# Kernel tuning notes

Measured on AMD Instinct MI355X. Metric: run time of the kernel, lower is better.

Reference implementation:

```python
import jax, jax.numpy as jnp
from jax import lax
import numpy as np

D_MODEL = 2048
BATCH = 4
SEQ = 8192
DEPTH = 4
DEC_BATCH = 8
DEC_SEQ = 32
PAST_LEN = 1024

CHUNK = 64
CONV_DIM = D_MODEL // 4
CONV_WIDTH = 3
ATT_HEAD_DIM = 128
ATT_DIM = D_MODEL // 2
ATT_HEADS = ATT_DIM // ATT_HEAD_DIM
BAND_CHUNKS = 8
BAND_PAST = BAND_CHUNKS * CHUNK
BAND_LEN = BAND_PAST + CHUNK
MAX_REL = 128
ML_HEAD_DIM = 128
ML_DIM = D_MODEL // 4
ML_HEADS = ML_DIM // ML_HEAD_DIM
D_FF = 4 * D_MODEL
EPS = 1e-6
NEG_INF = -1e30
IN_SPLITS = (CONV_DIM, CONV_DIM, CONV_DIM, ATT_DIM, ATT_DIM, ATT_DIM, ML_DIM, ML_DIM, ML_DIM, ML_DIM, ML_HEADS, ML_HEADS)
IN_DIM = sum(IN_SPLITS)


def rmsnorm(x, g):
    xf = x.astype(jnp.float32)
    y = xf * lax.rsqrt(jnp.mean(xf * xf, axis=-1, keepdims=True) + EPS)
    return (y * g.astype(jnp.float32)).astype(x.dtype)


def split_proj(proj):
    idx = [int(i) for i in np.cumsum(IN_SPLITS)[:-1]]
    return jnp.split(proj, idx, axis=-1)


def short_conv(xa, gate_b, gate_c, conv_w, buf):
    u = gate_c * xa
    u_ext = jnp.concatenate([buf.astype(u.dtype), u], axis=1)
    L = u.shape[1]
    y = sum(conv_w[j] * u_ext[:, j:j + L] for j in range(CONV_WIDTH))
    return gate_b * y, u_ext[:, -(CONV_WIDTH - 1):]


def band_attention(q, k, v, q_pos, k_pos, k_valid, rel_bias):
    s = jnp.einsum('bqhd,bkhd->bhqk', q, k).astype(jnp.float32) * (ATT_HEAD_DIM ** -0.5)
    rel = jnp.clip(q_pos[:, None] - k_pos[None, :], -MAX_REL, MAX_REL) + MAX_REL
    s = s + rel_bias.astype(jnp.float32)[:, rel][None]
    s = jnp.where(k_valid[None, None, None, :], s, NEG_INF)
    p = jax.nn.softmax(s, axis=-1)
    return jnp.einsum('bhqk,bkhd->bqhd', p.astype(v.dtype), v)


def prompt_attention(q, k, v, rel_bias):
    B, L = q.shape[0], q.shape[1]
    nc = L // CHUNK
    pad = ((0, 0), (BAND_PAST, 0), (0, 0), (0, 0))
    kp = jnp.pad(k, pad)
    vp = jnp.pad(v, pad)

    def one_chunk(c):
        start = c * CHUNK
        qc = lax.dynamic_slice_in_dim(q, start, CHUNK, axis=1)
        kb = lax.dynamic_slice_in_dim(kp, start, BAND_LEN, axis=1)
        vb = lax.dynamic_slice_in_dim(vp, start, BAND_LEN, axis=1)
        q_pos = start + jnp.arange(CHUNK)
        k_pos = start - BAND_PAST + jnp.arange(BAND_LEN)
        return band_attention(qc, kb, vb, q_pos, k_pos, k_pos >= 0, rel_bias)

    out = lax.map(one_chunk, jnp.arange(nc))
    return out.transpose(1, 0, 2, 3, 4).reshape(B, L, ATT_HEADS, ATT_HEAD_DIM)


def mlstm_chunk(state, q, k, v, log_i, log_f):
    c0, n0, m0 = state
    L = q.shape[2]
    b = jnp.cumsum(log_f, axis=-1)
    causal = jnp.tril(jnp.ones((L, L), dtype=bool))
    d = jnp.where(causal, b[..., :, None] - b[..., None, :] + log_i[..., None, :], -jnp.inf)
    inter = b + m0[..., None]
    m = jnp.maximum(inter, jnp.max(d, axis=-1))
    w_intra = jnp.exp(d - m[..., None])
    w_inter = jnp.exp(inter - m)
    s = jnp.einsum('bhtd,bhsd->bhts', q, k) * w_intra
    num = w_inter[..., None] * jnp.einsum('bhtd,bhde->bhte', q, c0) + jnp.einsum('bhts,bhse->bhte', s, v)
    den = w_inter * jnp.einsum('bhtd,bhd->bht', q, n0) + jnp.sum(s, axis=-1)
    h = num / jnp.maximum(jnp.abs(den), jnp.exp(-m))[..., None]
    b_last = b[..., -1]
    g = b_last[..., None] - b + log_i
    m_new = jnp.maximum(b_last + m0, jnp.max(g, axis=-1))
    w_state = jnp.exp(g - m_new[..., None])
    decay = jnp.exp(b_last + m0 - m_new)
    kw = k * w_state[..., None]
    c_new = decay[..., None, None] * c0 + jnp.einsum('bhsd,bhse->bhde', kw, v)
    n_new = decay[..., None] * n0 + jnp.sum(kw, axis=2)
    return (c_new, n_new, m_new), h


def mlstm_prompt(q, k, v, li, lf):
    B, L = q.shape[0], q.shape[1]
    nc = L // CHUNK

    def to_chunks4(a):
        return a.reshape(B, nc, CHUNK, ML_HEADS, ML_HEAD_DIM).transpose(1, 0, 3, 2, 4)

    def to_chunks3(a):
        return a.reshape(B, nc, CHUNK, ML_HEADS).transpose(1, 0, 3, 2)

    init = (jnp.zeros((B, ML_HEADS, ML_HEAD_DIM, ML_HEAD_DIM), jnp.float32),
            jnp.zeros((B, ML_HEADS, ML_HEAD_DIM), jnp.float32),
            jnp.zeros((B, ML_HEADS), jnp.float32))

    def step(carry, xs):
        return mlstm_chunk(carry, *xs)

    xs = (to_chunks4(q), to_chunks4(k), to_chunks4(v), to_chunks3(li), to_chunks3(lf))
    final, h = lax.scan(step, init, xs)
    h = h.transpose(1, 0, 3, 2, 4).reshape(B, L, ML_HEADS, ML_HEAD_DIM)
    return h, final


def mlstm_sample(q, k, v, li, lf, state):
    st = tuple(a.astype(jnp.float32) for a in state)
    new_state, h = mlstm_chunk(st, q.transpose(0, 2, 1, 3), k.transpose(0, 2, 1, 3), v.transpose(0, 2, 1, 3),
                               li.transpose(0, 2, 1), lf.transpose(0, 2, 1))
    return h.transpose(0, 2, 1, 3), new_state


def trunk_layer(x, conv_buf, past_k, past_v, ml_state, norm_mix_g, w_in, conv_w, q_norm_g, k_norm_g, rel_bias,
                b_igate, b_fgate, mlstm_norm_g, w_out, norm_mlp_g, w_up, w_down):
    B, L, _ = x.shape
    h = rmsnorm(x, norm_mix_g)
    xa, gb, gc, q, k, v, mq, mk, mv, mo, ig, fg = split_proj(h @ w_in)
    ya, conv_new = short_conv(xa, gb, gc, conv_w, conv_buf)
    q = rmsnorm(q.reshape(B, L, ATT_HEADS, ATT_HEAD_DIM), q_norm_g)
    k = rmsnorm(k.reshape(B, L, ATT_HEADS, ATT_HEAD_DIM), k_norm_g)
    v = v.reshape(B, L, ATT_HEADS, ATT_HEAD_DIM)
    if past_k is None:
        att = prompt_attention(q, k, v, rel_bias)
        keep = min(BAND_PAST, L)
        k_rows, v_rows = k[:, L - keep:], v[:, L - keep:]
    else:
        lc = past_k.shape[1]
        kb = jnp.concatenate([past_k.astype(k.dtype), k], axis=1)
        vb = jnp.concatenate([past_v.astype(v.dtype), v], axis=1)
        k_pos = jnp.arange(-lc, L)
        att = band_attention(q, kb, vb, jnp.arange(L), k_pos, jnp.ones((lc + L,), dtype=bool), rel_bias)
        k_rows, v_rows = k, v
    mq = mq.reshape(B, L, ML_HEADS, ML_HEAD_DIM).astype(jnp.float32)
    mk = mk.reshape(B, L, ML_HEADS, ML_HEAD_DIM).astype(jnp.float32) * (ML_HEAD_DIM ** -0.5)
    mv = mv.reshape(B, L, ML_HEADS, ML_HEAD_DIM).astype(jnp.float32)
    li = (ig + b_igate).astype(jnp.float32)
    lf = jax.nn.log_sigmoid((fg + b_fgate).astype(jnp.float32))
    if ml_state is None:
        h_ml, ml_new = mlstm_prompt(mq, mk, mv, li, lf)
    else:
        h_ml, ml_new = mlstm_sample(mq, mk, mv, li, lf, ml_state)
    yc = rmsnorm(h_ml, mlstm_norm_g.reshape(ML_HEADS, ML_HEAD_DIM)).astype(x.dtype)
    yc = yc * jax.nn.sigmoid(mo).reshape(B, L, ML_HEADS, ML_HEAD_DIM)
    mixed = jnp.concatenate([ya, att.reshape(B, L, ATT_DIM), yc.reshape(B, L, ML_DIM)], axis=-1)
    x = x + mixed @ w_out
    h2 = rmsnorm(x, norm_mlp_g)
    x = x + jnp.square(jax.nn.relu(h2 @ w_up)) @ w_down
    return x, conv_new, k_rows, v_rows, ml_new


def setup_inputs(seed: int = 0) -> dict:
    key = jax.random.key(seed)
    ks = jax.random.split(key, 24)

    def nrm(k, shape, scale):
        return jax.random.normal(k, shape, jnp.float32) * scale

    att_rows = min(BAND_PAST, PAST_LEN)
    return {
        "x_prompt": nrm(ks[0], (BATCH, SEQ, D_MODEL), 1.0),
        "x_sample": nrm(ks[1], (DEC_BATCH, DEC_SEQ, D_MODEL), 1.0),
        "cache_att_k": nrm(ks[2], (DEPTH, DEC_BATCH, att_rows, ATT_HEADS, ATT_HEAD_DIM), 1.0),
        "cache_att_v": nrm(ks[3], (DEPTH, DEC_BATCH, att_rows, ATT_HEADS, ATT_HEAD_DIM), 1.0),
        "state_conv": nrm(ks[4], (DEPTH, DEC_BATCH, CONV_WIDTH - 1, CONV_DIM), 1.0),
        "state_mlstm_c": nrm(ks[5], (DEPTH, DEC_BATCH, ML_HEADS, ML_HEAD_DIM, ML_HEAD_DIM), 0.5),
        "state_mlstm_n": nrm(ks[6], (DEPTH, DEC_BATCH, ML_HEADS, ML_HEAD_DIM), 0.5),
        "state_mlstm_m": nrm(ks[7], (DEPTH, DEC_BATCH, ML_HEADS), 1.0),
        "norm_mix_g": 1.0 + nrm(ks[8], (DEPTH, D_MODEL), 0.05),
        "w_in": nrm(ks[9], (DEPTH, D_MODEL, IN_DIM), D_MODEL ** -0.5),
        "conv_w": nrm(ks[10], (DEPTH, CONV_WIDTH, CONV_DIM), CONV_WIDTH ** -0.5),
        "q_norm_g": 1.0 + nrm(ks[11], (DEPTH, ATT_HEAD_DIM), 0.05),
        "k_norm_g": 1.0 + nrm(ks[12], (DEPTH, ATT_HEAD_DIM), 0.05),
        "rel_bias": nrm(ks[13], (DEPTH, ATT_HEADS, 2 * MAX_REL + 1), 0.2),
        "b_igate": nrm(ks[14], (DEPTH, ML_HEADS), 0.1),
        "b_fgate": jnp.linspace(3.0, 6.0, ML_HEADS, dtype=jnp.float32)[None, :] + nrm(ks[15], (DEPTH, ML_HEADS), 0.1),
        "mlstm_norm_g": 1.0 + nrm(ks[16], (DEPTH, ML_DIM), 0.05),
        "w_out": nrm(ks[17], (DEPTH, D_MODEL, D_MODEL), D_MODEL ** -0.5),
        "norm_mlp_g": 1.0 + nrm(ks[18], (DEPTH, D_MODEL), 0.05),
        "w_up": nrm(ks[19], (DEPTH, D_MODEL, D_FF), D_MODEL ** -0.5),
        "w_down": nrm(ks[20], (DEPTH, D_FF, D_MODEL), D_FF ** -0.5),
    }


def reference(x_prompt, x_sample, cache_att_k, cache_att_v, state_conv, state_mlstm_c, state_mlstm_n, state_mlstm_m,
              norm_mix_g, w_in, conv_w, q_norm_g, k_norm_g, rel_bias, b_igate, b_fgate, mlstm_norm_g, w_out,
              norm_mlp_g, w_up, w_down):
    yp, ys = x_prompt, x_sample
    pc, pk, pv, pcc, pn, pm = [], [], [], [], [], []
    sc, sk, sv, scc, sn, sm = [], [], [], [], [], []
    for l in range(DEPTH):
        params = (norm_mix_g[l], w_in[l], conv_w[l], q_norm_g[l], k_norm_g[l], rel_bias[l], b_igate[l], b_fgate[l],
                  mlstm_norm_g[l], w_out[l], norm_mlp_g[l], w_up[l], w_down[l])
        zero_buf = jnp.zeros((yp.shape[0], CONV_WIDTH - 1, CONV_DIM), yp.dtype)
        yp, cb, kr, vr, (c_, n_, m_) = trunk_layer(yp, zero_buf, None, None, None, *params)
        pc.append(cb); pk.append(kr); pv.append(vr); pcc.append(c_); pn.append(n_); pm.append(m_)
        ys, cb, kr, vr, (c_, n_, m_) = trunk_layer(ys, state_conv[l], cache_att_k[l], cache_att_v[l],
                                                   (state_mlstm_c[l], state_mlstm_n[l], state_mlstm_m[l]), *params)
        sc.append(cb); sk.append(kr); sv.append(vr); scc.append(c_); sn.append(n_); sm.append(m_)
    p_conv, p_k, p_v = jnp.stack(pc), jnp.stack(pk), jnp.stack(pv)
    p_c, p_n, p_m = jnp.stack(pcc), jnp.stack(pn), jnp.stack(pm)
    s_conv, s_k, s_v = jnp.stack(sc), jnp.stack(sk), jnp.stack(sv)
    s_c, s_n, s_m = jnp.stack(scc), jnp.stack(sn), jnp.stack(sm)
    return (yp, ys, p_conv, p_k, p_v, p_c, p_n, p_m, s_conv, s_k, s_v, s_c, s_n, s_m)
```

## Files before the change

### kernel.hip

```cpp
#include <hip/hip_runtime.h>
#include <cstdio>
#include <cstdint>

#ifndef MK_PER_PHASE
#define MK_PER_PHASE 0
#endif

#ifndef PH_EN
#define PH_EN 0x3ff
#endif
#ifndef PE_EN
#define PE_EN 0xf
#endif
#ifndef WGM_B
#define WGM_B 4
#endif
#ifndef WGM_F
#define WGM_F 4
#endif
#ifndef WGM_H
#define WGM_H 4
#endif
#ifndef WGM_I
#define WGM_I 4
// ... 11 lines not shown
typedef float f32x16 __attribute__((ext_vector_type(16)));
typedef unsigned u32x2 __attribute__((ext_vector_type(2)));
typedef unsigned u32x4 __attribute__((ext_vector_type(4)));

constexpr int D = 2048, NB = 4, SEQ = 8192, DEPTH = 4, SBATCH = 8, SSEQ = 32;
constexpr int MP = NB * SEQ, MS = SBATCH * SSEQ, MR = MP + MS;
constexpr int NH = 8, HD = 128, MH = 4;
constexpr int NPROJ = 6656, IN_DIM = 6664, FF = 8192;
constexpr int C_XA = 0, C_GB = 512, C_GC = 1024, C_Q = 1536, C_K = 2560, C_V = 3584, C_MQ = 4608, C_MK = 5120, C_MV = 5632, C_MO = 6144;
constexpr int KEEP = 512;
constexpr int SKV_ROWS = 640;
constexpr float EPS = 1e-6f;
constexpr float LOG2E = 1.4426950408889634f;
constexpr int NGRP = SEQ / 256;

constexpr size_t O_YP = 0, O_YS = O_YP + (size_t)MP * D, O_PCONV = O_YS + (size_t)MS * D, O_PK = O_PCONV + (size_t)DEPTH * NB * 2 * 512,
                 O_PV = O_PK + (size_t)DEPTH * NB * KEEP * 1024, O_PC = O_PV + (size_t)DEPTH * NB * KEEP * 1024, O_PN = O_PC + (size_t)DEPTH * NB * MH * HD * HD,
                 O_PM = O_PN + (size_t)DEPTH * NB * MH * HD, O_SCONV = O_PM + (size_t)DEPTH * NB * MH, O_SK = O_SCONV + (size_t)DEPTH * SBATCH * 2 * 512,
                 O_SV = O_SK + (size_t)DEPTH * SBATCH * SSEQ * 1024, O_SC = O_SV + (size_t)DEPTH * SBATCH * SSEQ * 1024, O_SN = O_SC + (size_t)DEPTH * SBATCH * MH * HD * HD,
                 O_SM = O_SN + (size_t)DEPTH * SBATCH * MH * HD, O_END = O_SM + (size_t)DEPTH * SBATCH * MH;

constexpr size_t al256(size_t x) { return (x + 255) / 256 * 256; }
constexpr size_t WS_CTL = 0, CTL_BYTES = 1u << 20;
constexpr size_t WS_WIN = CTL_BYTES;
constexpr size_t WS_WOUT = WS_WIN + (size_t)NPROJ * D * 2;
constexpr size_t WS_WUP = WS_WOUT + (size_t)D * D * 2;
constexpr size_t WS_WDN = WS_WUP + (size_t)FF * D * 2;
constexpr size_t WS_H = WS_WDN + (size_t)D * FF * 2;
constexpr size_t WS_XB = WS_H + (size_t)MR * D * 2;
constexpr size_t WS_BIG = WS_XB + (size_t)MR * D * 2;
constexpr size_t BIG_BYTES = (size_t)MR * FF * 2;
constexpr size_t WS_CLOC = WS_BIG + al256((size_t)MR * NPROJ * 2);
constexpr size_t WS_C0 = WS_CLOC + (size_t)16 * NGRP * HD * HD * 4;
constexpr size_t WS_NLOC = WS_C0 + (size_t)16 * NGRP * HD * HD * 2;
constexpr size_t WS_N0 = WS_NLOC + (size_t)16 * NGRP * HD * 4;
constexpr size_t WS_MSC = WS_N0 + (size_t)16 * NGRP * HD * 4;
constexpr size_t WS_MIX_END = WS_MSC + (size_t)16 * NGRP * 4 * 4;
static_assert(WS_MIX_END <= WS_BIG + BIG_BYTES, "mLSTM scratch fits in the free top of BIG");
constexpr size_t WS_GATE = WS_BIG + BIG_BYTES;
constexpr size_t SKV_IMG = (size_t)SBATCH * SKV_ROWS * 1024 * 2;
constexpr size_t WS_SK = WS_GATE + (size_t)MR * 8 * 4;
constexpr size_t WS_SV = WS_SK + 2 * SKV_IMG;
constexpr size_t WS_RSTD = WS_SV + 2 * SKV_IMG;
constexpr size_t WS_END = WS_RSTD + (size_t)MR * 4;
static_assert(WS_END <= 1235000000ull, "workspace budget");

constexpr int RING_BYTES = 131072;
constexpr int MISC_OFF = RING_BYTES;
constexpr int SCR_OFF = MISC_OFF + 256;
constexpr int LDS_BYTES = 147456;
constexpr int NWAVES = 8, NTHREADS = 512;
// ... 440 lines not shown
struct Ctx {
    LAS unsigned char* lds; int tid, lane, wave, G, vcu;
};
constexpr int NPH_LAYER = 9, NPHASES = DEPTH * NPH_LAYER;
__device__ __forceinline__ int hw_tid(int wave) { int ln; asm volatile("v_mbcnt_lo_u32_b32 %0, -1, 0\n\tv_mbcnt_hi_u32_b32 %0, -1, %0" : "=v"(ln)); return wave * 64 + ln; }
__device__ __forceinline__ Ctx relaunder(const Ctx& c) { Ctx d = c; const int t = hw_tid(c.wave); d.tid = t; d.lane = t & 63; return d; }

__device__ __forceinline__ void transpose_item(const float* W, int K, int ldn, int nblk, bf16* WT, LAS float* scr, int item, int lane, const float* gain = nullptr) {
    const int kb = item / nblk, nb = item % nblk, k0 = 64 * kb, n0 = 32 * nb;
    const int c = lane & 7;
    f32x4 g0 = (f32x4){1.f, 1.f, 1.f, 1.f}, g1 = g0;
    if (gain) { g0 = *(const f32x4*)(gain + k0 + 8 * c); g1 = *(const f32x4*)(gain + k0 + 8 * c + 4); }
#pragma unroll 8
    for (int i = 0; i < 32; ++i) { const int kk = 2 * i + (lane >> 5); scr[kk * 33 + (lane & 31)] = W[(size_t)(k0 + kk) * ldn + n0 + (lane & 31)]; }
    LDS_WAIT(); asm volatile("" ::: "memory");
#pragma unroll
    for (int j = 0; j < 4; ++j) { const int n = (lane >> 3) + 8 * j; const LAS float* s = scr + (8 * c) * 33 + n;
        u32x4 o; o.x = cvtpk(s[0 * 33] * g0[0], s[1 * 33] * g0[1]); o.y = cvtpk(s[2 * 33] * g0[2], s[3 * 33] * g0[3]); o.z = cvtpk(s[4 * 33] * g1[0], s[5 * 33] * g1[1]); o.w = cvtpk(s[6 * 33] * g1[2], s[7 * 33] * g1[3]);
        *(GAS u32x4*)(WT + (size_t)(n0 + n) * K + k0 + 8 * c) = o; }
    LDS_WAIT(); asm volatile("" ::: "memory");
}
__device__ __forceinline__ void convert_weights(const Args& a, const Ctx& c, int l) {
    LAS float* scr = (LAS float*)(c.lds + c.wave * 16384);
    const int gw = c.vcu * NWAVES + c.wave, NGW = c.G * NWAVES;
    constexpr int I_IN = (D / 64) * (NPROJ / 32), I_OUT = (D / 64) * (D / 32), I_UP = (D / 64) * (FF / 32), I_DN = (FF / 64) * (D / 32), I_L = I_IN + I_OUT + I_UP + I_DN;
    for (int it = gw; it < I_L; it += NGW) {
        int r = it;
        if (r < I_IN) { transpose_item(a.w_in + (size_t)l * D * IN_DIM, D, IN_DIM, NPROJ / 32, (bf16*)(a.ws + WS_WIN), scr, r, c.lane, a.norm_mix_g + (size_t)l * D); continue; } r -= I_IN;
        if (r < I_OUT) { transpose_item(a.w_out + (size_t)l * D * D, D, D, D / 32, (bf16*)(a.ws + WS_WOUT), scr, r, c.lane); continue; } r -= I_OUT;
        if (r < I_UP) { transpose_item(a.w_up + (size_t)l * D * FF, D, FF, FF / 32, (bf16*)(a.ws + WS_WUP), scr, r, c.lane, a.norm_mlp_g + (size_t)l * D); continue; } r -= I_UP;
        transpose_item(a.w_down + (size_t)l * FF * D, FF, D, D / 32, (bf16*)(a.ws + WS_WDN), scr, r, c.lane);
    }
}

__device__ __forceinline__ void build_kv_image(const Args& a, int w, int nw, int tid, int l) {
    bf16* SK = (bf16*)(a.ws + WS_SK + (size_t)(l & 1) * SKV_IMG); bf16* SV = (bf16*)(a.ws + WS_SV + (size_t)(l & 1) * SKV_IMG);
    const unsigned gt = (unsigned)w * NTHREADS + tid, NT = (unsigned)nw * NTHREADS;
    constexpr unsigned NCH = (unsigned)SBATCH * 512 * 1024 / 8;
    for (unsigned i = gt; i < 2 * NCH; i += NT) {
        const bool isv = i >= NCH; const unsigned j = isv ? i - NCH : i; const unsigned e = j * 8; const unsigned b = e / (512 * 1024); const unsigned rem = e % (512 * 1024);
        const float* src = (isv ? a.cache_v : a.cache_k) + ((size_t)(l * SBATCH + b) * 512 * 1024) + rem;
        const f32x4 x0 = *(const f32x4*)src, x1 = *(const f32x4*)(src + 4);
        u32x4 w4; w4.x = cvtpk(x0.x, x0.y); w4.y = cvtpk(x0.z, x0.w); w4.z = cvtpk(x1.x, x1.y); w4.w = cvtpk(x1.z, x1.w);
        *(u32x4*)((isv ? SV : SK) + (size_t)b * SKV_ROWS * 1024 + rem) = w4;
    }
    constexpr unsigned NZ = (unsigned)SBATCH * (SKV_ROWS - 544) * 1024 / 8;
    for (unsigned i = gt; i < 2 * NZ; i += NT) {
        const bool isv = i >= NZ; const unsigned j = isv ? i - NZ : i; const unsigned e = j * 8; const unsigned b = e / ((SKV_ROWS - 544) * 1024); const unsigned rem = e % ((SKV_ROWS - 544) * 1024);
        { const unsigned z = __float_as_uint(opaque_zero()); *(u32x4*)((isv ? SV : SK) + ((size_t)b * SKV_ROWS + 544) * 1024 + rem) = (u32x4){z, z, z, z}; }
    }
}
__device__ __forceinline__ float log_sigmoid(float x) { return fminf(x, 0.f) - fast_log(1.0f + fast_exp(-fabsf(x))); }
template <bool FIRST  >
__device__ __forceinline__ void phase_norm(const Args& a, const Ctx& c_in0, int l) {
    const Ctx c = relaunder(c_in0);
    bf16* XB = (bf16*)(a.ws + WS_XB); bf16* H = (bf16*)(a.ws + WS_H);
    const float* g = (FIRST ? a.norm_mix_g : a.norm_mlp_g) + (size_t)l * D;
    LAS float* Wg = (LAS float*)c.lds;
    if (FIRST) {
        convert_weights(a, c, l);
        __syncthreads();
        const float* wsrc = a.w_in + (size_t)l * D * IN_DIM + NPROJ;
        for (int idx = c.tid; idx < 8 * D; idx += NTHREADS) { const int k = idx >> 3, o = idx & 7; Wg[o * D + k] = wsrc[(size_t)k * IN_DIM + o]; }
        __syncthreads();
    }
    const int gw = c.vcu * NWAVES + c.wave, NGW = c.G * NWAVES;
    f32x4 gv[8];
#pragma unroll
    for (int j = 0; j < 8; ++j) gv[j] = *(const f32x4*)(g + 4 * c.lane + 256 * j);
    for (int row = gw; row < MR; row += NGW) {
        f32x4 v[8]; float s = 0.f;
        if (FIRST && l == 0) {
            const float* src = row < MP ? a.x_prompt + (size_t)row * D : a.x_sample + (size_t)(row - MP) * D;
#pragma unroll
            for (int j = 0; j < 8; ++j) v[j] = *(const f32x4*)(src + 4 * c.lane + 256 * j);
#pragma unroll
            for (int j = 0; j < 8; ++j) { u32x2 w; w.x = cvtpk(v[j].x, v[j].y); w.y = cvtpk(v[j].z, v[j].w); *(u32x2*)(XB + (size_t)row * D + 4 * c.lane + 256 * j) = w; }
        } else {
            u32x2 w[8];
#pragma unroll
            for (int j = 0; j < 8; ++j) w[j] = *(const u32x2*)(XB + (size_t)row * D + 4 * c.lane + 256 * j);
#pragma unroll
            for (int j = 0; j < 8; ++j) v[j] = (f32x4){bflo(w[j].x), bfhi(w[j].x), bflo(w[j].y), bfhi(w[j].y)};
        }
// ... 355 lines not shown
        if (act) { ATT_SCORE_SOFTMAX(jt, sk); } else STEP_FILL();
        if (!skew && act) pv_d0(o, ldsb + VRING + sv * 16384 + v_rd_base(lane), pa0, pa1, pa2, pa3);
        sk = sk == 2 ? 0 : sk + 1; sv = (sv + 1) & 3;
    }
    if (skew && pact) { const int svp = sv >= 1 ? sv - 1 : 3; pv_d0(o, ldsb + VRING + svp * 16384 + v_rd_base(lane), pa0, pa1, pa2, pa3); }
#undef STEP_FILL
#undef TIDX
#undef ATT_FILL
    if (hi == 0) li_l[r32] = l_reg;
    RING_WAIT_BAR(0);
    const int ost = ldsb + wid * 8192;
#pragma unroll
    for (int r = 0; r < 16; ++r) { const int orow = crow(r, hi); const float rl = __builtin_amdgcn_rcpf(li_l[orow]);
#pragma unroll
        for (int d0 = 0; d0 < 4; ++d0) *(LAS bf16*)(uintptr_t)(unsigned)(ost + orow * 256 + (d0 * 32 + r32) * 2) = (bf16)(cvtpk(o[d0][r] * rl, 0.f) & 0xffffu); }
    asm volatile("s_waitcnt lgkmcnt(0)" ::: "memory");
    if (do_store) {
#pragma unroll
        for (int i = 0; i < 8; ++i) { const int ch = i * 64 + lane, row = ch >> 4, c16 = ch & 15;
            const u32x4 w = *(const LAS u32x4*)(uintptr_t)(unsigned)(ost + row * 256 + c16 * 16);
            *(u32x4*)(Ob + (size_t)(qrow + row) * LDO + c16 * 8) = w; }
    }
}
__device__ __forceinline__ void attn_stream(const Args& a, const Ctx& c, int l) {
    constexpr int NATT = NB * NH * 32;
    if (c.vcu >= NATT) return;
    int tid = c.tid; asm volatile("" : "+v"(tid));
    const int wid = c.wave, lane = tid & 63, r32 = lane & 31, hi = lane >> 5;
    const int ldsb = (int)(uintptr_t)c.lds;
    constexpr int VRING = 49152;
    LAS float* wsf = (LAS float*)(c.lds + 114688) + wid * 64; LAS float* li_l = wsf; LAS float* al_l = wsf + 32;
    LAS float* BR = (LAS float*)(c.lds + SCR_OFF);
    const bf16* PROJ = (const bf16*)(a.ws + WS_BIG); bf16* MIX = (bf16*)(a.ws + WS_H);
    const int gq = c.vcu & 31, h = (c.vcu >> 5) & 7, b0 = c.vcu >> 8, db = c.G >> 8, nun = (NB - b0 + db - 1) / db;
    const int c0 = 4 * gq, jstart = c0 >= 8 ? 0 : 8 - c0, NT = 12 - jstart, ci = wid >> 1;
    const int alo = ci - jstart < 0 ? 0 : ci - jstart, ahi = ci + 8 - jstart, kend = NT * 64;
    const int R0 = (ci + 8 - jstart) * 64 + (wid & 1) * 32, rot = gq >= 2 ? (8 * gq + 8) % 12 : 0, qrow = wid * 32;
    const float* bias_g = a.rel_bias + (size_t)(l * NH + h) * 257;
    constexpr int LDK = NPROJ, LDO = D;
    asm volatile("s_waitcnt lgkmcnt(0)" ::: "memory"); __builtin_amdgcn_s_barrier(); asm volatile("" ::: "memory");
    const DmaMap dm = dma_map(lane, wid, LDK);
    const size_t tile_step = (size_t)64 * LDK;
    const unsigned dbase = (unsigned)ldsb + (unsigned)wid * 1024u;
#define ATT_FILL(kt_, vt_, sk_, sv_) do { const unsigned dk_ = dbase + (unsigned)(sk_) * 16384u, dv_ = dbase + VRING + (unsigned)(sv_) * 16384u; \
        glds16s(kt_, dm.k0, dk_); glds16s(kt_, dm.k1, dk_ + 8192u); glds16s(vt_, dm.v0, dv_); glds16s(vt_, dm.v1, dv_ + 8192u); } while (0)
#define TIDX(s_) ((s_) + rot - (((s_) + rot) >= NT ? NT : 0))
    const bf16* Qb = PROJ + (size_t)(b0 * SEQ + c0 * 64) * NPROJ + C_Q + h * HD;
    const bf16* Kh = PROJ + (size_t)(b0 * SEQ + (c0 - 8 + jstart) * 64) * NPROJ + C_K + h * HD;
    const bf16* Vh = PROJ + (size_t)(b0 * SEQ + (c0 - 8 + jstart) * 64) * NPROJ + C_V + h * HD;
    bf16* Ob = MIX + (size_t)(b0 * SEQ + c0 * 64) * D + 512 + h * HD;
    const size_t dproj = (size_t)db * SEQ * NPROJ, dmix = (size_t)db * SEQ * D;
    { const int t0_ = TIDX(0), t1_ = TIDX(1);
      ATT_FILL(Kh + t0_ * tile_step, Vh + t0_ * tile_step, 0, 0);
      ATT_FILL(Kh + t1_ * tile_step, Vh + t1_ * tile_step, 1, 1); }
    if (tid < 321) { const int i = tid - 64; BR[tid] = bias_g[256 - (i < 0 ? 0 : i)] * LOG2E; }
    bf16x8 qr[8];
    { const bf16* Qw = Qb + (size_t)(qrow + r32) * NPROJ + hi * 8;
#pragma unroll
      for (int d0 = 0; d0 < 8; ++d0) qr[d0] = *(const bf16x8*)(Qw + d0 * 16); }
    const bool skew = wid >= 4;
    int sk = 0, sv = 0;
#pragma unroll 1
    for (int ui = 0; ui < nun; ++ui) {
        const bool has_next = ui + 1 < nun;
        const bf16* Khn = Kh + dproj; const bf16* Vhn = Vh + dproj;
#pragma unroll
        for (int d0 = 0; d0 < 8; ++d0) { u32x4 w = *reinterpret_cast<u32x4*>(&qr[d0]); asm volatile("" : "+v"(w)); qr[d0] = *reinterpret_cast<bf16x8*>(&w); }
        asm volatile("" ::: "memory");
        float m_reg = -1e30f, l_reg = 0.f; f32x16 o[4] = {f32x16{}, f32x16{}, f32x16{}, f32x16{}};
        bf16x8 pa0 = bf16x8{}, pa1 = bf16x8{}, pa2 = bf16x8{}, pa3 = bf16x8{};
        bool pact = false;
        for (int j = 0; j < NT; ++j) {
            if (j + 1 < NT || has_next) RING_WAIT_BAR(4); else RING_WAIT_BAR(0);
#define STEP_FILL() do { const int fk = sk >= 1 ? sk - 1 : 2, fv = sv >= 2 ? sv - 2 : sv + 2;                                                                  \
                if (j + 2 < NT) { const int tf = TIDX(j + 2); ATT_FILL(Kh + tf * tile_step, Vh + tf * tile_step, fk, fv); }                                         \
                else if (has_next) { const int tf = TIDX(j + 2 - NT); ATT_FILL(Khn + tf * tile_step, Vhn + tf * tile_step, fk, fv); } } while (0)
            const int jt = TIDX(j);
            const bool act = (jt >= alo && jt <= ahi);
            if (skew && pact) { const int svp = sv >= 1 ? sv - 1 : 3; pv_d0(o, ldsb + VRING + svp * 16384 + v_rd_base(lane), pa0, pa1, pa2, pa3); }
            pact = act;
            if (act) { ATT_SCORE_SOFTMAX(jt, sk); } else STEP_FILL();
            if (!skew && act) pv_d0(o, ldsb + VRING + sv * 16384 + v_rd_base(lane), pa0, pa1, pa2, pa3);
            sk = sk == 2 ? 0 : sk + 1; sv = (sv + 1) & 3;
        }
        if (skew && pact) { const int svp = sv >= 1 ? sv - 1 : 3; pv_d0(o, ldsb + VRING + svp * 16384 + v_rd_base(lane), pa0, pa1, pa2, pa3); }
#undef STEP_FILL
        if (has_next) { const bf16* Qw = Qb + dproj + (size_t)(qrow + r32) * NPROJ + hi * 8;
#pragma unroll
            for (int d0 = 0; d0 < 8; ++d0) qr[d0] = *(const bf16x8*)(Qw + d0 * 16); }
        if (hi == 0) li_l[r32] = l_reg;
        asm volatile("s_waitcnt lgkmcnt(0)" ::: "memory"); __builtin_amdgcn_s_barrier(); asm volatile("" ::: "memory");
        const int ost = ldsb + VRING + (((wid < 4 ? sv + 2 : sv + 3) & 3) * 16384) + (wid & 3) * 4096;
#pragma unroll
        for (int hf = 0; hf < 2; ++hf) {
#pragma unroll
            for (int r = 0; r < 16; ++r) { const int orow = crow(r, hi); const float rl = __builtin_amdgcn_rcpf(li_l[orow]);
#pragma unroll
                for (int dd = 0; dd < 2; ++dd) *(LAS bf16*)(uintptr_t)(unsigned)(ost + orow * 128 + (dd * 32 + r32) * 2) = (bf16)(cvtpk(o[2 * hf + dd][r] * rl, 0.f) & 0xffffu); }
            asm volatile("s_waitcnt lgkmcnt(0)" ::: "memory");
#pragma unroll
            for (int i = 0; i < 4; ++i) { const int ch = i * 64 + lane, row = ch >> 3, c16 = ch & 7;
                const u32x4 w = *(const LAS u32x4*)(uintptr_t)(unsigned)(ost + row * 128 + c16 * 16);
                *(u32x4*)(Ob + (size_t)(qrow + row) * LDO + hf * 64 + c16 * 8) = w; }
            asm volatile("s_waitcnt lgkmcnt(0)" ::: "memory");
        }
        Qb += dproj; Kh += dproj; Vh += dproj; Ob += dmix;
    }
#undef TIDX
#undef ATT_FILL
}
#undef ATT_SCORE_SOFTMAX

__device__ __forceinline__ void m3_unit(const Args& a, const Ctx& c, int l, int unit) {
    const int g = unit & 31, bh = unit >> 5, b = bh >> 2, h = bh & 3;
    const bf16* PROJ = (const bf16*)(a.ws + WS_BIG); bf16* MIX = (bf16*)(a.ws + WS_H);
    const float* GATE = (const float*)(a.ws + WS_GATE);
    int tid = c.tid; asm volatile("" : "+v"(tid));
    const int wid = c.wave, lane = tid & 63, r32 = lane & 31, hi = lane >> 5;
    LAS float* scr = (LAS float*)(c.lds + SCR_OFF);
    LAS float* A_S = scr;
    LAS float* M_T = scr + 256;
    LAS float* B_T = scr + 512;
    LAS float* N0L = scr + 768;
    LAS float* TOT = scr + 896;
    const int ldsb = (int)(uintptr_t)c.lds;
    LAS float* wsf = (LAS float*)(c.lds + 98304) + wid * 64;
    const int row0 = b * SEQ + g * 256;
    const float m0 = ((const float*)(a.ws + WS_MSC))[(size_t)unit * 4 + 2];
    asm volatile("s_waitcnt vmcnt(0) lgkmcnt(0)" ::: "memory"); __builtin_amdgcn_s_barrier(); asm volatile("" ::: "memory");
    const DmaMap dm = dma_map(lane, wid, NPROJ); const DmaMap dc = dma_map(lane, wid, HD);
// ... 183 lines not shown
      const float mf[8] = {bflo(mo.x), bfhi(mo.x), bflo(mo.y), bfhi(mo.y), bflo(mo.z), bfhi(mo.z), bflo(mo.w), bfhi(mo.w)};
#pragma unroll
      for (int k = 0; k < 8; ++k) y[k] = y[k] * rstd * (1.0f / (1.0f + fast_exp(-mf[k])));
      u32x4 w; w.x = cvtpk(y[0], y[1]); w.y = cvtpk(y[2], y[3]); w.z = cvtpk(y[4], y[5]); w.w = cvtpk(y[6], y[7]);
      *(u32x4*)(MIX + (size_t)(row0 + t) * D + 1536 + h * HD + e0) = w; }
    { const float decay = SC[3]; const int dg = tg * 32; float acc[32];
#pragma unroll
      for (int i = 0; i < 32; ++i) acc[i] = C0[(size_t)(dg + i) * HD + e] * decay;
      for (int s = 0; s < 32; ++s) { const float vv = V[s * P + e] * WST[s];
#pragma unroll
          for (int i = 0; i < 32; i += 4) { const f32x4 k4 = *(const LAS f32x4*)(Kk + s * P + dg + i); acc[i] += k4.x * vv; acc[i + 1] += k4.y * vv; acc[i + 2] += k4.z * vv; acc[i + 3] += k4.w * vv; } }
      float* oc = a.out + O_SC + sidx * HD * HD;
#pragma unroll
      for (int i = 0; i < 32; ++i) oc[(size_t)(dg + i) * HD + e] = acc[i];
      if (tid < 128) { float v = decay * N0[tid]; for (int s = 0; s < 32; ++s) v += WST[s] * Kk[s * P + tid]; a.out[O_SN + sidx * HD + tid] = v; }
      if (tid == 0) a.out[O_SM + sidx] = SC[2]; }
}

__device__ __forceinline__ void phase_e(const Args& a, const Ctx& c_in0, int l) {
    const Ctx c = relaunder(c_in0);
    const bf16* PROJ = (const bf16*)(a.ws + WS_BIG); bf16* MIX = (bf16*)(a.ws + WS_H);
    constexpr int NATT = NB * NH * 32;
#if (PE_EN & 1)
    if ((c.G & 255) == 0) attn_stream(a, c, l);
    else
    for (int u = c.vcu; u < NATT; u += c.G) {
        const int gq = u & 31, bhh = u >> 5, b = bhh >> 3, h = bhh & 7;
        const int c0 = 4 * gq, jstart = c0 >= 8 ? 0 : 8 - c0, NT = 12 - jstart, ci = c.wave >> 1;
        const int krow0 = b * SEQ + (c0 - 8 + jstart) * 64;
        const int alo = ci - jstart, ahi = ci + 8 - jstart;
        const int R0 = (ci + 8 - jstart) * 64 + (c.wave & 1) * 32;
        attn_unit(c, PROJ + (size_t)(b * SEQ + c0 * 64) * NPROJ + C_Q + h * HD, NPROJ, c.wave * 32, PROJ + (size_t)krow0 * NPROJ + C_K + h * HD, PROJ + (size_t)krow0 * NPROJ + C_V + h * HD, NPROJ,
                  NT, alo < 0 ? 0 : alo, ahi, NT * 64, R0, a.rel_bias + (size_t)(l * NH + h) * 257, MIX + (size_t)(b * SEQ + c0 * 64) * D + 512 + h * HD, D, true, nullptr,
                  gq >= 2 ? (8 * gq + 8) % 12 : 0);
    }
#endif
#if (PE_EN & 4)
    for (int u = c.vcu; u < 16 * NGRP; u += c.G) m3_unit(a, c, l, u);
#endif
}
__device__ __forceinline__ void sample_kv_prep(const Args& a, const Ctx& c, int l, int b, int h) {
    int tid = c.tid; asm volatile("" : "+v"(tid));
    const int lane = tid & 63, row = tid >> 4, c8 = (tid & 15) * 8;
    const bf16* PROJ = (const bf16*)(a.ws + WS_BIG);
    bf16* SK = (bf16*)(a.ws + WS_SK + (size_t)(l & 1) * SKV_IMG); bf16* SV = (bf16*)(a.ws + WS_SV + (size_t)(l & 1) * SKV_IMG);
    const size_t ro = (size_t)(MP + b * SSEQ + row) * NPROJ + h * HD + c8;
    const u32x4 kq = *(const u32x4*)(PROJ + ro + C_K), vq = *(const u32x4*)(PROJ + ro + C_V);
    float x[8] = {bflo(kq.x), bfhi(kq.x), bflo(kq.y), bfhi(kq.y), bflo(kq.z), bfhi(kq.z), bflo(kq.w), bfhi(kq.w)};
    float ss = 0.f;
#pragma unroll
    for (int i = 0; i < 8; ++i) ss += x[i] * x[i];
    ss += shx(ss, 1, lane); ss += shx(ss, 2, lane); ss += shx(ss, 4, lane); ss += shx(ss, 8, lane);
    const float rk = fast_rsqrt(ss * (1.f / HD) + EPS);
    const float* gk = a.k_norm_g + l * HD + c8; const f32x4 g0 = *(const f32x4*)gk, g1 = *(const f32x4*)(gk + 4);
    x[0] *= rk * g0[0]; x[1] *= rk * g0[1]; x[2] *= rk * g0[2]; x[3] *= rk * g0[3]; x[4] *= rk * g1[0]; x[5] *= rk * g1[1]; x[6] *= rk * g1[2]; x[7] *= rk * g1[3];
    u32x4 o; o.x = cvtpk(x[0], x[1]); o.y = cvtpk(x[2], x[3]); o.z = cvtpk(x[4], x[5]); o.w = cvtpk(x[6], x[7]);
    const size_t io = ((size_t)b * SKV_ROWS + 512 + row) * 1024 + h * HD + c8;
    *(u32x4*)(SK + io) = o; *(u32x4*)(SV + io) = vq;
// ... 32 lines not shown
    volatile LAS unsigned* MISC = (volatile LAS unsigned*)(c.lds + MISC_OFF);
    { const int t0 = hw_tid(c.wave); if (t0 < 16) MISC[t0] = 0u; }
    __syncthreads();
    unsigned* barw = (unsigned*)(get_args().ws + WS_CTL) + 4096;
    XcdBarrier bar; bar.bar = barw; bar.x = 0; bar.st = nullptr;
    const int lo = args.ph_lo, hi = args.ph_hi;
    const bool multi = (hi - lo) > 1;
    if (multi) bar = xcd_barrier_post(barw, MISC + 8, hw_tid(c.wave) == 0);
#define IN(k) (lo <= (k) && (k) < hi)
#define SEAM(k) do { if (IN(k) && IN((k) + 1)) xcd_barrier(bar.bar, bar.x, bar.st, c.wave); } while (0)
    for (int l = 0; l < DEPTH; ++l) {
        const int pb = l * NPH_LAYER;
        if (IN(pb + 0)) {
#if (PH_EN >> 1) & 1
            { const Args A_ = get_args(); phase_norm<true>(A_, c, l); }
#if (PH_DUP >> 1) & 1
            { __syncthreads(); const Args A_ = get_args(); phase_norm<true>(A_, c, l); }
#endif
#endif
 __syncthreads(); SEAM(pb + 0); }
        if (IN(pb + 1)) {
            const Args A_ = get_args(); bf16* H = (bf16*)(A_.ws + WS_H); bf16* BIG = (bf16*)(A_.ws + WS_BIG);
            bf16* XBp = (bf16*)(A_.ws + WS_XB); const float* RS = (const float*)(A_.ws + WS_RSTD);
            pg8::Gemm g{XBp, (const bf16*)(A_.ws + WS_WIN), MP, NPROJ, D}; pg8::StaticOrder S; S.init(MP, NPROJ, c.G, (int)blockIdx.x, WGM_B);
            pg8::EpiProj E{BIG, NPROJ, A_.q_norm_g + l * HD, A_.k_norm_g + l * HD, (LAS float*)(c.lds + SCR_OFF), RS};

#if (PH_EN >> 2) & 1
            for (int rep_ = 0, nrep_ = ((PH_DUP >> 2) & 1) ? A_.rep : 1; rep_ < nrep_; ++rep_) pg8::gemm_phase<pg8::EpiProj, pg8::StaticOrder, true, true>(c.lds, g, S, E, c.wave);
            { SEpiBf16 SE{BIG + (size_t)MP * NPROJ, NPROJ, 0, RS + MP}; sample_gemm(c.lds, c.wave, c.vcu, c.G, XBp + (size_t)MP * D, g.Bt, NPROJ, D, SE); }
#endif

            SEAM(pb + 1);
        }
        if (IN(pb + 2)) {
#if (PH_EN >> 3) & 1
            { const Args A_ = get_args(); phase_c<true>(A_, c, l); }
#if (PH_DUP >> 3) & 1
            { __syncthreads(); const Args A_ = get_args(); phase_c<false>(A_, c, l); }
#endif
#endif
 SEAM(pb + 2); }
        if (IN(pb + 3)) {
#if (PH_EN >> 4) & 1
            { const Args A_ = get_args(); phase_d(A_, c, l); }
            { const Args A_ = get_args(); if (l + 1 < DEPTH) build_kv_image(A_, c.vcu, c.G, hw_tid(c.wave), l + 1); }
#if (PH_DUP >> 4) & 1
            { __syncthreads(); const Args A_ = get_args(); phase_d(A_, c, l); }
#endif
#endif
 SEAM(pb + 3); }
        if (IN(pb + 4)) {
#if (PH_EN >> 5) & 1
            { const Args A_ = get_args(); phase_e(A_, c, l); }
#if (PH_DUP >> 5) & 1
            { __syncthreads(); const Args A_ = get_args(); phase_e(A_, c, l); }
#endif
#endif
 __syncthreads(); SEAM(pb + 4); }
        if (IN(pb + 5)) {
            const Args A_ = get_args(); bf16* H = (bf16*)(A_.ws + WS_H);
            pg8::Gemm g{H, (const bf16*)(A_.ws + WS_WOUT), MP, D, D}; pg8::StaticOrder S; S.init(MP, D, c.G, (int)blockIdx.x, WGM_F);
            pg8::EpiResAdd E{(bf16*)(A_.ws + WS_XB), A_.out, D, false};

#if (PH_EN >> 6) & 1
            pg8::gemm_phase<pg8::EpiResAdd, pg8::StaticOrder, true, true>(c.lds, g, S, E, c.wave);
            { SEpiResAdd SE{(bf16*)(A_.ws + WS_XB) + (size_t)MP * D, A_.out + (size_t)MP * D, D, false}; sample_gemm<SEpiResAdd, 32>(c.lds, c.wave, c.vcu, c.G, H + (size_t)MP * D, g.Bt, D, D, SE); }
#if (PH_DUP >> 6) & 1
            { pg8::EpiBf16<0> E2{(bf16*)(A_.ws + WS_BIG), D, nullptr, (LAS float*)(c.lds + SCR_OFF)}; pg8::gemm_phase<pg8::EpiBf16<0>, pg8::StaticOrder, true, true>(c.lds, g, S, E2, c.wave); }
#endif
#endif

            SEAM(pb + 5);
        }
        if (IN(pb + 6)) {
#if (PH_EN >> 7) & 1
            { const Args A_ = get_args(); phase_norm<false>(A_, c, l); }
#if (PH_DUP >> 7) & 1
            { __syncthreads(); const Args A_ = get_args(); phase_norm<false>(A_, c, l); }
#endif
#endif
 SEAM(pb + 6); }
        if (IN(pb + 7)) {
            const Args A_ = get_args(); bf16* H = (bf16*)(A_.ws + WS_H); bf16* BIG = (bf16*)(A_.ws + WS_BIG);
            bf16* XBp = (bf16*)(A_.ws + WS_XB); const float* RS = (const float*)(A_.ws + WS_RSTD);
            pg8::Gemm g{XBp, (const bf16*)(A_.ws + WS_WUP), MP, FF, D}; pg8::StaticOrder S; S.init(MP, FF, c.G, (int)blockIdx.x, WGM_H);
            pg8::EpiBf16<1> E{BIG, FF, RS, (LAS float*)(c.lds + SCR_OFF)};

#if (PH_EN >> 8) & 1
            for (int rep_ = 0, nrep_ = ((PH_DUP >> 8) & 1) ? A_.rep : 1; rep_ < nrep_; ++rep_) pg8::gemm_phase<pg8::EpiBf16<1>, pg8::StaticOrder, true, true>(c.lds, g, S, E, c.wave);
            { SEpiBf16 SE{BIG + (size_t)MP * FF, FF, 1, RS + MP}; sample_gemm(c.lds, c.wave, c.vcu, c.G, XBp + (size_t)MP * D, g.Bt, FF, D, SE); }
#endif

            SEAM(pb + 7);
        }
        if (IN(pb + 8)) {
            const Args A_ = get_args(); bf16* BIG = (bf16*)(A_.ws + WS_BIG);
            pg8::Gemm g{BIG, (const bf16*)(A_.ws + WS_WDN), MP, D, FF}; pg8::StaticOrder S; S.init(MP, D, c.G, (int)blockIdx.x, WGM_I);
            pg8::EpiResAdd E{(bf16*)(A_.ws + WS_XB), A_.out, D, l == DEPTH - 1};

#if (PH_EN >> 9) & 1
            pg8::gemm_phase<pg8::EpiResAdd, pg8::StaticOrder, true, true>(c.lds, g, S, E, c.wave);
            { SEpiResAdd SE{(bf16*)(A_.ws + WS_XB) + (size_t)MP * D, A_.out + (size_t)MP * D, D, l == DEPTH - 1}; sample_gemm<SEpiResAdd, 32>(c.lds, c.wave, c.vcu, c.G, BIG + (size_t)MP * FF, g.Bt, D, FF, SE); }
#if (PH_DUP >> 9) & 1
            { pg8::EpiBf16<0> E2{(bf16*)(A_.ws + WS_H), D, nullptr, (LAS float*)(c.lds + SCR_OFF)}; pg8::gemm_phase<pg8::EpiBf16<0>, pg8::StaticOrder, true, true>(c.lds, g, S, E2, c.wave); }
#endif
#endif

            SEAM(pb + 8);
        }
    }
#undef IN
#undef SEAM
}

extern "C" void kernel_launch(void* const* d_in, const int* in_sizes, int n_in, void* d_out, int out_size, void* d_ws, size_t ws_size, hipStream_t stream) {
    static int grid = 0;
    if (grid == 0) {
        if (n_in != 21 || (size_t)out_size != O_END || ws_size < WS_END) { fprintf(stderr, "kernel_launch: shape mismatch n_in %d out %d ws %zu (need %zu)\n", n_in, out_size, ws_size, (size_t)WS_END); grid = -1; return; }
        int dev = 0, cus = 0, per_cu = 0;
        if (hipGetDevice(&dev) != hipSuccess || hipDeviceGetAttribute(&cus, hipDeviceAttributeMultiprocessorCount, dev) != hipSuccess) { grid = -1; return; }
// ... 22 lines not shown
```

Baseline: 13.07 ms.

## Double-buffer bf16 weights and convert next layer's weights inside attention idle slots

Weight transposition and bf16 conversion for layer l+1 now happens during layer l's mixing phase instead of at the start of each layer's norm phase. The converted weights go into one of two workspace buffers chosen by layer parity, and all GEMMs read from the matching buffer. In the streaming attention loop, conversion items are placed into iterations where a wave has inactive tiles, hiding their global loads behind the ring-buffer waits. Any leftover items are drained after attention. This costs double the weight workspace and adds more complex wait-count logic in the attention loop, and misplaced barriers could break correctness.

```diff
diff --git a/kernel.hip b/kernel.hip
--- a/kernel.hip
+++ b/kernel.hip
@@ -57,11 +57,12 @@
 
 constexpr size_t al256(size_t x) { return (x + 255) / 256 * 256; }
 constexpr size_t WS_CTL = 0, CTL_BYTES = 1u << 20;
+constexpr size_t WSET = ((size_t)NPROJ * D + (size_t)D * D + (size_t)FF * D + (size_t)D * FF) * 2;
 constexpr size_t WS_WIN = CTL_BYTES;
 constexpr size_t WS_WOUT = WS_WIN + (size_t)NPROJ * D * 2;
 constexpr size_t WS_WUP = WS_WOUT + (size_t)D * D * 2;
 constexpr size_t WS_WDN = WS_WUP + (size_t)FF * D * 2;
-constexpr size_t WS_H = WS_WDN + (size_t)D * FF * 2;
+constexpr size_t WS_H = WS_WIN + 2 * WSET;
 constexpr size_t WS_XB = WS_H + (size_t)MR * D * 2;
 constexpr size_t WS_BIG = WS_XB + (size_t)MR * D * 2;
 constexpr size_t BIG_BYTES = (size_t)MR * FF * 2;
@@ -548,15 +549,49 @@
 }
 __device__ __forceinline__ void convert_weights(const Args& a, const Ctx& c, int l) {
     LAS float* scr = (LAS float*)(c.lds + c.wave * 16384);
+    const size_t wo = (size_t)(l & 1) * WSET;
     const int gw = c.vcu * NWAVES + c.wave, NGW = c.G * NWAVES;
     constexpr int I_IN = (D / 64) * (NPROJ / 32), I_OUT = (D / 64) * (D / 32), I_UP = (D / 64) * (FF / 32), I_DN = (FF / 64) * (D / 32), I_L = I_IN + I_OUT + I_UP + I_DN;
     for (int it = gw; it < I_L; it += NGW) {
         int r = it;
-        if (r < I_IN) { transpose_item(a.w_in + (size_t)l * D * IN_DIM, D, IN_DIM, NPROJ / 32, (bf16*)(a.ws + WS_WIN), scr, r, c.lane, a.norm_mix_g + (size_t)l * D); continue; } r -= I_IN;
-        if (r < I_OUT) { transpose_item(a.w_out + (size_t)l * D * D, D, D, D / 32, (bf16*)(a.ws + WS_WOUT), scr, r, c.lane); continue; } r -= I_OUT;
-        if (r < I_UP) { transpose_item(a.w_up + (size_t)l * D * FF, D, FF, FF / 32, (bf16*)(a.ws + WS_WUP), scr, r, c.lane, a.norm_mlp_g + (size_t)l * D); continue; } r -= I_UP;
-        transpose_item(a.w_down + (size_t)l * FF * D, FF, D, D / 32, (bf16*)(a.ws + WS_WDN), scr, r, c.lane);
-    }
+        if (r < I_IN) { transpose_item(a.w_in + (size_t)l * D * IN_DIM, D, IN_DIM, NPROJ / 32, (bf16*)(a.ws + WS_WIN + wo), scr, r, c.lane, a.norm_mix_g + (size_t)l * D); continue; } r -= I_IN;
+        if (r < I_OUT) { transpose_item(a.w_out + (size_t)l * D * D, D, D, D / 32, (bf16*)(a.ws + WS_WOUT + wo), scr, r, c.lane); continue; } r -= I_OUT;
+        if (r < I_UP) { transpose_item(a.w_up + (size_t)l * D * FF, D, FF, FF / 32, (bf16*)(a.ws + WS_WUP + wo), scr, r, c.lane, a.norm_mlp_g + (size_t)l * D); continue; } r -= I_UP;
+        transpose_item(a.w_down + (size_t)l * FF * D, FF, D, D / 32, (bf16*)(a.ws + WS_WDN + wo), scr, r, c.lane);
+    }
+}
+struct ConvJob { const float* w_in; const float* w_out; const float* w_up; const float* w_down; const float* g_mix; const float* g_mlp; unsigned char* ws; int l, gw, ngw; };
+constexpr int CV_I_IN = (D / 64) * (NPROJ / 32), CV_I_OUT = (D / 64) * (D / 32), CV_I_UP = (D / 64) * (FF / 32), CV_I_DN = (FF / 64) * (D / 32), CV_I_L = CV_I_IN + CV_I_OUT + CV_I_UP + CV_I_DN;
+struct ConvItem { const float* W; bf16* WT; int gsel; int K, ldn, nblk, r; };
+constexpr int GT0_OFF = 116736, GT1_OFF = SCR_OFF + 2048;
+__device__ __forceinline__ ConvItem conv_item(const ConvJob& j, int it) {
+    const int l = j.l; const size_t wo = (size_t)(l & 1) * WSET; int r = it; ConvItem x;
+    if (r < CV_I_IN) { x = ConvItem{j.w_in + (size_t)l * D * IN_DIM, (bf16*)(j.ws + WS_WIN + wo), 1, D, IN_DIM, NPROJ / 32, r}; return x; } r -= CV_I_IN;
+    if (r < CV_I_OUT) { x = ConvItem{j.w_out + (size_t)l * D * D, (bf16*)(j.ws + WS_WOUT + wo), 0, D, D, D / 32, r}; return x; } r -= CV_I_OUT;
+    if (r < CV_I_UP) { x = ConvItem{j.w_up + (size_t)l * D * FF, (bf16*)(j.ws + WS_WUP + wo), 2, D, FF, FF / 32, r}; return x; } r -= CV_I_UP;
+    x = ConvItem{j.w_down + (size_t)l * FF * D, (bf16*)(j.ws + WS_WDN + wo), 0, FF, D, D / 32, r}; return x;
+}
+__device__ __forceinline__ void conv_load(const ConvJob& j, int it, int lane, float (&v)[32]) {
+    const ConvItem x = conv_item(j, it);
+    const int kb = x.r / x.nblk, nb = x.r % x.nblk;
+    const float* base = x.W + (size_t)(64 * kb) * x.ldn + 32 * nb;
+    const unsigned off = (unsigned)((32 * (lane >> 5)) * x.ldn + (lane & 31));
+#pragma unroll
+    for (int i = 0; i < 32; ++i) v[i] = (base + (size_t)i * x.ldn)[off];
+}
+__device__ __forceinline__ void conv_finish(const ConvJob& j, int it, int lane, float (&v)[32], LAS unsigned char* lds) {
+    const ConvItem x = conv_item(j, it);
+    const int kb = x.r / x.nblk, nb = x.r % x.nblk, k0 = 64 * kb + 32 * (lane >> 5), n = 32 * nb + (lane & 31);
+    if (x.gsel) { const LAS float* gp = (const LAS float*)(lds + (x.gsel == 1 ? GT0_OFF : GT1_OFF)) + k0;
+#pragma unroll
+        for (int q = 0; q < 8; ++q) { const f32x4 g = *(const LAS f32x4*)(gp + 4 * q); v[4 * q] *= g[0]; v[4 * q + 1] *= g[1]; v[4 * q + 2] *= g[2]; v[4 * q + 3] *= g[3]; } }
+#pragma unroll
+    for (int q = 0; q < 4; ++q) { u32x4 o; o.x = cvtpk(v[8 * q], v[8 * q + 1]); o.y = cvtpk(v[8 * q + 2], v[8 * q + 3]); o.z = cvtpk(v[8 * q + 4], v[8 * q + 5]); o.w = cvtpk(v[8 * q + 6], v[8 * q + 7]);
+        *(u32x4*)(x.WT + (size_t)n * x.K + k0 + 8 * q) = o; }
+}
+__device__ __forceinline__ bool conv_step(const ConvJob& j, int& k, int lane, LAS unsigned char* lds) {
+    const int it = j.gw + k * j.ngw; if (it >= CV_I_L) return false;
+    ++k; float v[32]; conv_load(j, it, lane, v); conv_finish(j, it, lane, v, lds); return true;
 }
 
 __device__ __forceinline__ void build_kv_image(const Args& a, int w, int nw, int tid, int l) {
@@ -584,8 +619,7 @@
     const float* g = (FIRST ? a.norm_mix_g : a.norm_mlp_g) + (size_t)l * D;
     LAS float* Wg = (LAS float*)c.lds;
     if (FIRST) {
-        convert_weights(a, c, l);
-        __syncthreads();
+        if (l == 0) { convert_weights(a, c, 0); __syncthreads(); }
         const float* wsrc = a.w_in + (size_t)l * D * IN_DIM + NPROJ;
         for (int idx = c.tid; idx < 8 * D; idx += NTHREADS) { const int k = idx >> 3, o = idx & 7; Wg[o * D + k] = wsrc[(size_t)k * IN_DIM + o]; }
         __syncthreads();
@@ -987,7 +1021,7 @@
             *(u32x4*)(Ob + (size_t)(qrow + row) * LDO + c16 * 8) = w; }
     }
 }
-__device__ __forceinline__ void attn_stream(const Args& a, const Ctx& c, int l) {
+__device__ __forceinline__ void attn_stream(const Args& a, const Ctx& c, int l, const bool docv, const ConvJob& cvj, int& cvk) {
     constexpr int NATT = NB * NH * 32;
     if (c.vcu >= NATT) return;
     int tid = c.tid; asm volatile("" : "+v"(tid));
@@ -1025,28 +1059,36 @@
       for (int d0 = 0; d0 < 8; ++d0) qr[d0] = *(const bf16x8*)(Qw + d0 * 16); }
     const bool skew = wid >= 4;
     int sk = 0, sv = 0;
+#define Q_CONSUME() do { _Pragma("unroll") for (int d0 = 0; d0 < 8; ++d0) { u32x4 w = *reinterpret_cast<u32x4*>(&qr[d0]); asm volatile("" : "+v"(w)); qr[d0] = *reinterpret_cast<bf16x8*>(&w); } asm volatile("" ::: "memory"); } while (0)
+    Q_CONSUME();
 #pragma unroll 1
     for (int ui = 0; ui < nun; ++ui) {
         const bool has_next = ui + 1 < nun;
         const bf16* Khn = Kh + dproj; const bf16* Vhn = Vh + dproj;
-#pragma unroll
-        for (int d0 = 0; d0 < 8; ++d0) { u32x4 w = *reinterpret_cast<u32x4*>(&qr[d0]); asm volatile("" : "+v"(w)); qr[d0] = *reinterpret_cast<bf16x8*>(&w); }
-        asm volatile("" ::: "memory");
         float m_reg = -1e30f, l_reg = 0.f; f32x16 o[4] = {f32x16{}, f32x16{}, f32x16{}, f32x16{}};
         bf16x8 pa0 = bf16x8{}, pa1 = bf16x8{}, pa2 = bf16x8{}, pa3 = bf16x8{};
-        bool pact = false;
+        bool pact = false, skipw = false;
         for (int j = 0; j < NT; ++j) {
-            if (j + 1 < NT || has_next) RING_WAIT_BAR(4); else RING_WAIT_BAR(0);
+            if (!skipw) { if (j + 1 < NT || has_next) RING_WAIT_BAR(4); else RING_WAIT_BAR(0); }
+            skipw = false;
 #define STEP_FILL() do { const int fk = sk >= 1 ? sk - 1 : 2, fv = sv >= 2 ? sv - 2 : sv + 2;                                                                  \
                 if (j + 2 < NT) { const int tf = TIDX(j + 2); ATT_FILL(Kh + tf * tile_step, Vh + tf * tile_step, fk, fv); }                                         \
                 else if (has_next) { const int tf = TIDX(j + 2 - NT); ATT_FILL(Khn + tf * tile_step, Vhn + tf * tile_step, fk, fv); } } while (0)
             const int jt = TIDX(j);
             const bool act = (jt >= alo && jt <= ahi);
-            if (skew && pact) { const int svp = sv >= 1 ? sv - 1 : 3; pv_d0(o, ldsb + VRING + svp * 16384 + v_rd_base(lane), pa0, pa1, pa2, pa3); }
+            const bool ppv = skew && pact;
+            if (ppv) { const int svp = sv >= 1 ? sv - 1 : 3; pv_d0(o, ldsb + VRING + svp * 16384 + v_rd_base(lane), pa0, pa1, pa2, pa3); }
             pact = act;
             if (act) { ATT_SCORE_SOFTMAX(jt, sk); } else STEP_FILL();
             if (!skew && act) pv_d0(o, ldsb + VRING + sv * 16384 + v_rd_base(lane), pa0, pa1, pa2, pa3);
             sk = sk == 2 ? 0 : sk + 1; sv = (sv + 1) & 3;
+            const int cit = cvj.gw + cvk * cvj.ngw;
+            if (docv && !act && !ppv && j + 1 < NT && cit < CV_I_L) {
+                float cvv[32]; conv_load(cvj, cit, lane, cvv); ++cvk;
+                if (j + 2 < NT || has_next) RING_WAIT_BAR(36); else RING_WAIT_BAR(32);
+                conv_finish(cvj, cit, lane, cvv, c.lds);
+                skipw = true;
+            }
         }
         if (skew && pact) { const int svp = sv >= 1 ? sv - 1 : 3; pv_d0(o, ldsb + VRING + svp * 16384 + v_rd_base(lane), pa0, pa1, pa2, pa3); }
 #undef STEP_FILL
@@ -1070,7 +1112,9 @@
             asm volatile("s_waitcnt lgkmcnt(0)" ::: "memory");
         }
         Qb += dproj; Kh += dproj; Vh += dproj; Ob += dmix;
-    }
+        if (has_next) Q_CONSUME();
+    }
+#undef Q_CONSUME
 #undef TIDX
 #undef ATT_FILL
 }
@@ -1300,7 +1344,14 @@
     const bf16* PROJ = (const bf16*)(a.ws + WS_BIG); bf16* MIX = (bf16*)(a.ws + WS_H);
     constexpr int NATT = NB * NH * 32;
 #if (PE_EN & 1)
-    if ((c.G & 255) == 0) attn_stream(a, c, l);
+    const bool hasjob = l + 1 < DEPTH;
+    const ConvJob job{a.w_in, a.w_out, a.w_up, a.w_down, a.norm_mix_g, a.norm_mlp_g, a.ws, l + 1, c.vcu * NWAVES + c.wave, c.G * NWAVES}; int cvk = 0;
+    if (hasjob) {
+        __syncthreads();
+        *(LAS f32x4*)(c.lds + GT0_OFF + c.tid * 16) = *(const f32x4*)(a.norm_mix_g + (size_t)(l + 1) * D + c.tid * 4);
+        *(LAS f32x4*)(c.lds + GT1_OFF + c.tid * 16) = *(const f32x4*)(a.norm_mlp_g + (size_t)(l + 1) * D + c.tid * 4);
+    }
+    if ((c.G & 255) == 0) attn_stream(a, c, l, hasjob, job, cvk);
     else
     for (int u = c.vcu; u < NATT; u += c.G) {
         const int gq = u & 31, bhh = u >> 5, b = bhh >> 3, h = bhh & 7;
@@ -1312,6 +1363,7 @@
                   NT, alo < 0 ? 0 : alo, ahi, NT * 64, R0, a.rel_bias + (size_t)(l * NH + h) * 257, MIX + (size_t)(b * SEQ + c0 * 64) * D + 512 + h * HD, D, true, nullptr,
                   gq >= 2 ? (8 * gq + 8) % 12 : 0);
     }
+    if (hasjob) { while (conv_step(job, cvk, c.lane, c.lds)) {} }
 #endif
 #if (PE_EN & 4)
     for (int u = c.vcu; u < 16 * NGRP; u += c.G) m3_unit(a, c, l, u);
@@ -1390,7 +1442,7 @@
         if (IN(pb + 1)) {
             const Args A_ = get_args(); bf16* H = (bf16*)(A_.ws + WS_H); bf16* BIG = (bf16*)(A_.ws + WS_BIG);
             bf16* XBp = (bf16*)(A_.ws + WS_XB); const float* RS = (const float*)(A_.ws + WS_RSTD);
-            pg8::Gemm g{XBp, (const bf16*)(A_.ws + WS_WIN), MP, NPROJ, D}; pg8::StaticOrder S; S.init(MP, NPROJ, c.G, (int)blockIdx.x, WGM_B);
+            pg8::Gemm g{XBp, (const bf16*)(A_.ws + WS_WIN + (size_t)(l & 1) * WSET), MP, NPROJ, D}; pg8::StaticOrder S; S.init(MP, NPROJ, c.G, (int)blockIdx.x, WGM_B);
             pg8::EpiProj E{BIG, NPROJ, A_.q_norm_g + l * HD, A_.k_norm_g + l * HD, (LAS float*)(c.lds + SCR_OFF), RS};
 
 #if (PH_EN >> 2) & 1
@@ -1427,7 +1479,7 @@
  __syncthreads(); SEAM(pb + 4); }
         if (IN(pb + 5)) {
             const Args A_ = get_args(); bf16* H = (bf16*)(A_.ws + WS_H);
-            pg8::Gemm g{H, (const bf16*)(A_.ws + WS_WOUT), MP, D, D}; pg8::StaticOrder S; S.init(MP, D, c.G, (int)blockIdx.x, WGM_F);
+            pg8::Gemm g{H, (const bf16*)(A_.ws + WS_WOUT + (size_t)(l & 1) * WSET), MP, D, D}; pg8::StaticOrder S; S.init(MP, D, c.G, (int)blockIdx.x, WGM_F);
             pg8::EpiResAdd E{(bf16*)(A_.ws + WS_XB), A_.out, D, false};
 
 #if (PH_EN >> 6) & 1
@@ -1451,7 +1503,7 @@
         if (IN(pb + 7)) {
             const Args A_ = get_args(); bf16* H = (bf16*)(A_.ws + WS_H); bf16* BIG = (bf16*)(A_.ws + WS_BIG);
             bf16* XBp = (bf16*)(A_.ws + WS_XB); const float* RS = (const float*)(A_.ws + WS_RSTD);
-            pg8::Gemm g{XBp, (const bf16*)(A_.ws + WS_WUP), MP, FF, D}; pg8::StaticOrder S; S.init(MP, FF, c.G, (int)blockIdx.x, WGM_H);
+            pg8::Gemm g{XBp, (const bf16*)(A_.ws + WS_WUP + (size_t)(l & 1) * WSET), MP, FF, D}; pg8::StaticOrder S; S.init(MP, FF, c.G, (int)blockIdx.x, WGM_H);
             pg8::EpiBf16<1> E{BIG, FF, RS, (LAS float*)(c.lds + SCR_OFF)};
 
 #if (PH_EN >> 8) & 1
@@ -1463,7 +1515,7 @@
         }
         if (IN(pb + 8)) {
             const Args A_ = get_args(); bf16* BIG = (bf16*)(A_.ws + WS_BIG);
-            pg8::Gemm g{BIG, (const bf16*)(A_.ws + WS_WDN), MP, D, FF}; pg8::StaticOrder S; S.init(MP, D, c.G, (int)blockIdx.x, WGM_I);
+            pg8::Gemm g{BIG, (const bf16*)(A_.ws + WS_WDN + (size_t)(l & 1) * WSET), MP, D, FF}; pg8::StaticOrder S; S.init(MP, D, c.G, (int)blockIdx.x, WGM_I);
             pg8::EpiResAdd E{(bf16*)(A_.ws + WS_XB), A_.out, D, l == DEPTH - 1};
 
 #if (PH_EN >> 9) & 1
```

Result: no change. 13.03 ms, median of 2 (-0.3%).
